# Performance work log

Hardware: AMD Instinct MI355X
Metric: run time of the kernel (lower is better)

## Reference

```python
import math
import jax
import jax.numpy as jnp
from jax import lax

D_MODEL = 1024
BATCH = 4
SEQ = 8192
DEPTH = 4
DEC_BATCH = 16
DEC_SEQ = 16
PAST_LEN = 2048

CHUNK = 64
N_MIXERS = 2
N_GDN = (DEPTH + 1) // 2
N_DIFF = DEPTH // 2
RMS_EPS = 1e-6
F32 = jnp.float32

GDN_HEADS = 8
GDN_DK = 128
GDN_DV = 128
GDN_QK_WIDTH = GDN_HEADS * GDN_DK
GDN_WIDTH = GDN_HEADS * GDN_DV
CONV_WIDTH = 4
GDN_CONV_CH = 2 * GDN_QK_WIDTH + GDN_WIDTH
GDN_IN = GDN_CONV_CH + GDN_WIDTH + 2 * GDN_HEADS

DIFF_HEADS = 8
DIFF_QK_DIM = 64
DIFF_V_DIM = 2 * DIFF_QK_DIM
DIFF_QK_WIDTH = DIFF_HEADS * 2 * DIFF_QK_DIM
DIFF_WIDTH = DIFF_HEADS * DIFF_V_DIM
DIFF_IN = 2 * DIFF_QK_WIDTH + 2 * DIFF_WIDTH
Q_BLOCK = 128
ROPE_THETA = 10000.0


def rmsnorm(x, w):
    xf = x.astype(F32)
    y = xf * lax.rsqrt(jnp.mean(xf * xf, axis=-1, keepdims=True) + RMS_EPS)
    return (y * w.astype(F32)).astype(x.dtype)


def l2norm(x):
    return x * lax.rsqrt(jnp.sum(x * x, axis=-1, keepdims=True) + 1e-6)


def rope(x, pos):
    half = x.shape[-1] // 2
    inv = 1.0 / (ROPE_THETA ** (jnp.arange(half, dtype=F32) / half))
    ang = pos.astype(F32)[:, None] * inv[None, :]
    cos = jnp.cos(ang)[None, :, None, :]
    sin = jnp.sin(ang)[None, :, None, :]
    xf = x.astype(F32)
    x1, x2 = xf[..., :half], xf[..., half:]
    return jnp.concatenate([x1 * cos - x2 * sin, x2 * cos + x1 * sin], axis=-1).astype(x.dtype)


def causal_conv(u, buf, w):
    T = u.shape[1]
    full = jnp.concatenate([buf, u], axis=1)
    y = full[:, 0:T] * w[0]
    for j in range(1, CONV_WIDTH):
        y = y + full[:, j:j + T] * w[j]
    return jax.nn.silu(y), full[:, -(CONV_WIDTH - 1):]


def gdn_chunked(q, k, v, g, beta, s0, chunk):
    B, T, H, _ = q.shape
    dv = v.shape[-1]
    n = T // chunk

    def blocks(a):
        return jnp.swapaxes(a.reshape((B, n, chunk, H) + a.shape[3:]), 2, 3)

    q, k, v, g, beta = blocks(q), blocks(k), blocks(v), blocks(g), blocks(beta)
    G = jnp.cumsum(g, axis=-1)
    idx = jnp.arange(chunk)
    incl = idx[:, None] >= idx[None, :]
    strict = idx[:, None] > idx[None, :]
    decay = jnp.exp(jnp.where(incl, G[..., :, None] - G[..., None, :], -jnp.inf))
    kb = k * beta[..., None]
    A = jnp.where(strict, jnp.einsum("bnhid,bnhjd->bnhij", kb, k) * decay, 0.0)
    eye = jnp.eye(chunk, dtype=q.dtype)
    rhs = jnp.concatenate([v * beta[..., None], kb * jnp.exp(G)[..., None]], axis=-1)
    sol = lax.linalg.triangular_solve(eye + A, rhs, left_side=True, lower=True, unit_diagonal=True)
    u_intra, w = sol[..., :dv], sol[..., dv:]
    qk = jnp.einsum("bnhid,bnhjd->bnhij", q, k) * decay
    qg = q * jnp.exp(G)[..., None]
    kd = k * jnp.exp(G[..., -1:] - G)[..., None]
    g_last = jnp.exp(G[..., -1])

    def step(s, xs):
        u_i, w_i, qk_i, qg_i, kd_i, gl_i = xs
        u = u_i - jnp.einsum("bhcd,bhde->bhce", w_i, s)
        o = jnp.einsum("bhcd,bhde->bhce", qg_i, s) + jnp.einsum("bhij,bhje->bhie", qk_i, u)
        s = s * gl_i[..., None, None] + jnp.einsum("bhcd,bhce->bhde", kd_i, u)
        return s, o

    xs = (jnp.moveaxis(u_intra, 1, 0), jnp.moveaxis(w, 1, 0), jnp.moveaxis(qk, 1, 0),
          jnp.moveaxis(qg, 1, 0), jnp.moveaxis(kd, 1, 0), jnp.moveaxis(g_last, 1, 0))
    s_final, o = lax.scan(step, s0, xs)
    o = jnp.swapaxes(jnp.moveaxis(o, 0, 1), 2, 3).reshape(B, T, H, dv)
    return o, s_final


def gdn_mixer(h, conv_buf, s0, w_in, conv_w, a_log, dt_bias, o_norm, w_out):
    B, T, _ = h.shape
    proj = h @ w_in
    i1 = GDN_CONV_CH
    i2 = i1 + GDN_WIDTH
    i3 = i2 + GDN_HEADS
    qkv, z, a, b = proj[..., :i1], proj[..., i1:i2], proj[..., i2:i3], proj[..., i3:]
    qkv_c, new_buf = causal_conv(qkv, conv_buf, conv_w)
    qkv_c = qkv_c.astype(F32)
    q = l2norm(qkv_c[..., :GDN_QK_WIDTH].reshape(B, T, GDN_HEADS, GDN_DK)) * (GDN_DK ** -0.5)
    k = l2norm(qkv_c[..., GDN_QK_WIDTH:2 * GDN_QK_WIDTH].reshape(B, T, GDN_HEADS, GDN_DK))
    v = qkv_c[..., 2 * GDN_QK_WIDTH:].reshape(B, T, GDN_HEADS, GDN_DV)
    g = -jnp.exp(a_log.astype(F32)) * jax.nn.softplus(a.astype(F32) + dt_bias.astype(F32))
    beta = jax.nn.sigmoid(b.astype(F32))
    o, s_new = gdn_chunked(q, k, v, g, beta, s0.astype(F32), min(CHUNK, T))
    o = rmsnorm(o, o_norm) * jax.nn.silu(z.astype(F32).reshape(B, T, GDN_HEADS, GDN_DV))
    y = o.reshape(B, T, GDN_WIDTH).astype(h.dtype) @ w_out
    return y, new_buf, s_new.astype(s0.dtype)


def diff_project(h, w_in, pos):
    B, T, _ = h.shape
    proj = h @ w_in
    i1 = DIFF_QK_WIDTH
    i2 = 2 * DIFF_QK_WIDTH
    i3 = i2 + DIFF_WIDTH
    q = rope(proj[..., :i1].reshape(B, T, 2 * DIFF_HEADS, DIFF_QK_DIM), pos)
    k = rope(proj[..., i1:i2].reshape(B, T, 2 * DIFF_HEADS, DIFF_QK_DIM), pos)
    q = q.reshape(B, T, DIFF_HEADS, 2, DIFF_QK_DIM)
    k = k.reshape(B, T, DIFF_HEADS, 2, DIFF_QK_DIM)
    v = proj[..., i2:i3].reshape(B, T, DIFF_HEADS, DIFF_V_DIM)
    z = proj[..., i3:]
    return q, k, v, z


def diff_lambda(lq1, lk1, lq2, lk2, lam_init):
    return (jnp.exp(jnp.sum(lq1.astype(F32) * lk1.astype(F32)))
            - jnp.exp(jnp.sum(lq2.astype(F32) * lk2.astype(F32))) + lam_init)


def diff_attend(q, k, v, lam, mask):
    s = jnp.einsum("bqhcd,bkhcd->bhcqk", q.astype(F32) * (DIFF_QK_DIM ** -0.5), k.astype(F32))
    if mask is not None:
        s = jnp.where(mask, s, -jnp.inf)
    p = jax.nn.softmax(s, axis=-1)
    a = p[:, :, 0] - lam * p[:, :, 1]
    return jnp.einsum("bhqk,bkhe->bqhe", a, v.astype(F32))


def diff_attend_prompt(q, k, v, lam):
    B, T = q.shape[:2]
    nb = T // Q_BLOCK
    qb = jnp.swapaxes(q.reshape(B, nb, Q_BLOCK, DIFF_HEADS, 2, DIFF_QK_DIM), 0, 1)
    key_chunk = jnp.arange(T) // CHUNK

    def block(args):
        q_blk, bi = args
        q_chunk = (bi * Q_BLOCK + jnp.arange(Q_BLOCK)) // CHUNK
        mask = key_chunk[None, :] <= q_chunk[:, None]
        return diff_attend(q_blk, k, v, lam, mask)

    o = lax.map(block, (qb, jnp.arange(nb)))
    return jnp.swapaxes(o, 0, 1).reshape(B, T, DIFF_HEADS, DIFF_V_DIM)


def diff_output(o, z, subln, lam_init, w_out, dtype):
    B, T = o.shape[:2]
    o = rmsnorm(o, subln) * (1.0 - lam_init)
    o = o.reshape(B, T, DIFF_WIDTH) * jax.nn.silu(z.astype(F32))
    return o.astype(dtype) @ w_out


def trunk(x, c, pos, conv_bufs, gdn_states, past_k, past_v, p):
    B, T, _ = x.shape
    c_act = jax.nn.silu(c.astype(F32))
    states, convs, ks, vs = [], [], [], []
    for i in range(DEPTH):
        j = i // N_MIXERS
        ada = c_act @ p["w_ada"][i].astype(F32) + p["b_ada"][i].astype(F32)
        shift, scale, gate = jnp.split(ada[:, None, :], 3, axis=-1)
        h = (rmsnorm(x, p["norm_pre"][i]).astype(F32) * (1.0 + scale) + shift).astype(x.dtype)
        if i % N_MIXERS == 0:
            out, buf, st = gdn_mixer(h, conv_bufs[j], gdn_states[j], p["w_in_gdn"][j], p["conv_gdn"][j],
                                     p["a_log_gdn"][j], p["dt_bias_gdn"][j], p["onorm_gdn"][j],
                                     p["w_out_gdn"][j])
            convs.append(buf)
            states.append(st)
        else:
            lam_init = 0.8 - 0.6 * math.exp(-0.3 * i)
            lam = diff_lambda(p["lam_q1"][j], p["lam_k1"][j], p["lam_q2"][j], p["lam_k2"][j], lam_init)
            q, k, v, z = diff_project(h, p["w_in_diff"][j], pos)
            if past_k is None:
                o = diff_attend_prompt(q, k, v, lam)
            else:
                k_all = jnp.concatenate([past_k[j].reshape(B, -1, DIFF_HEADS, 2, DIFF_QK_DIM), k], axis=1)
                v_all = jnp.concatenate([past_v[j], v], axis=1)
                o = diff_attend(q, k_all, v_all, lam, None)
            out = diff_output(o, z, p["subln_diff"][j], lam_init, p["w_out_diff"][j], x.dtype)
            ks.append(k.reshape(B, T, DIFF_HEADS, 2 * DIFF_QK_DIM))
            vs.append(v)
        x = x + (gate * rmsnorm(out, p["norm_post"][i]).astype(F32)).astype(x.dtype)
    return x, jnp.stack(states), jnp.stack(convs), jnp.stack(ks), jnp.stack(vs)


def setup_inputs(seed: int = 0) -> dict:
    key = jax.random.key(seed)
    ks = iter(jax.random.split(key, 32))

    def nrm(shape, s=1.0):
        return jax.random.normal(next(ks), shape, F32) * s

    def unif(shape, lo, hi):
        return jax.random.uniform(next(ks), shape, F32, lo, hi)

    dt = jnp.exp(unif((N_GDN, GDN_HEADS), math.log(1e-3), math.log(1e-1)))
    return {
        "x_prompt": nrm((BATCH, SEQ, D_MODEL)),
        "x_sample": nrm((DEC_BATCH, DEC_SEQ, D_MODEL)),
        "c_prompt": nrm((BATCH, D_MODEL)),
        "c_sample": nrm((DEC_BATCH, D_MODEL)),
        "state_gdn": nrm((N_GDN, DEC_BATCH, GDN_HEADS, GDN_DK, GDN_DV), 0.1),
        "cache_conv": nrm((N_GDN, DEC_BATCH, CONV_WIDTH - 1, GDN_CONV_CH)),
        "cache_k": nrm((N_DIFF, DEC_BATCH, PAST_LEN, DIFF_HEADS, 2 * DIFF_QK_DIM)),
        "cache_v": nrm((N_DIFF, DEC_BATCH, PAST_LEN, DIFF_HEADS, DIFF_V_DIM)),
        "norm_pre": 1.0 + nrm((DEPTH, D_MODEL), 0.02),
        "norm_post": 1.0 + nrm((DEPTH, D_MODEL), 0.02),
        "w_ada": nrm((DEPTH, D_MODEL, 3 * D_MODEL), 0.5 * D_MODEL ** -0.5),
        "b_ada": nrm((DEPTH, 3 * D_MODEL), 0.02),
        "w_in_gdn": nrm((N_GDN, D_MODEL, GDN_IN), D_MODEL ** -0.5),
        "conv_gdn": nrm((N_GDN, CONV_WIDTH, GDN_CONV_CH), CONV_WIDTH ** -0.5),
        "a_log_gdn": jnp.log(unif((N_GDN, GDN_HEADS), 1.0, 16.0)),
        "dt_bias_gdn": dt + jnp.log(-jnp.expm1(-dt)),
        "onorm_gdn": 1.0 + nrm((N_GDN, GDN_DV), 0.02),
        "w_out_gdn": nrm((N_GDN, GDN_WIDTH, D_MODEL), GDN_WIDTH ** -0.5),
        "w_in_diff": nrm((N_DIFF, D_MODEL, DIFF_IN), D_MODEL ** -0.5),
        "lam_q1": nrm((N_DIFF, DIFF_QK_DIM), 0.1),
        "lam_k1": nrm((N_DIFF, DIFF_QK_DIM), 0.1),
        "lam_q2": nrm((N_DIFF, DIFF_QK_DIM), 0.1),
        "lam_k2": nrm((N_DIFF, DIFF_QK_DIM), 0.1),
        "subln_diff": 1.0 + nrm((N_DIFF, DIFF_V_DIM), 0.02),
        "w_out_diff": nrm((N_DIFF, DIFF_WIDTH, D_MODEL), DIFF_WIDTH ** -0.5),
    }


# ... rest of the reference not shown
```

## Files before the change

kernel.hip:

```cpp
#include <hip/hip_runtime.h>
#include <hip/hip_cooperative_groups.h>
#include <cstdio>
namespace cg = cooperative_groups;

#define DI __device__ __forceinline__
#define LAS __attribute__((address_space(3)))
typedef unsigned short bf16_t;
typedef short bf16x8 __attribute__((ext_vector_type(8)));
typedef short s16x4 __attribute__((ext_vector_type(4)));
typedef float f32x2 __attribute__((ext_vector_type(2)));
typedef float f32x4 __attribute__((ext_vector_type(4)));
typedef float f32x16 __attribute__((ext_vector_type(16)));
typedef unsigned u32x2 __attribute__((ext_vector_type(2)));
typedef unsigned u32x4 __attribute__((ext_vector_type(4)));
typedef __bf16 bf16x2_t __attribute__((ext_vector_type(2)));

#define REP_G1 1
#define REP_SCAN 1
#define REP_ATTN 1
#define REP_GIN 1
#define REP_GOUT 1
#define REP_PREP 1
DI int opaque_i(int v) { asm volatile("" : "+s"(v)); return v; }
constexpr int D = 1024, TP = 8192, BP = 4, BS = 16, TS = 16, PAST = 2048;
constexpr int MP = BP * TP, MS = BS * TS, M = MP + MS, NB = BP + BS;
constexpr int NPROJ = 4096;
constexpr int KSROWS = 2112;
constexpr int NITEM_P = 4096, NITEM = 4224;
constexpr size_t ITEM_BYTES = 90112;
constexpr float RMS_EPS = 1e-6f;
constexpr float QSCALE = 0.125f * 1.4426950408889634f;

constexpr size_t OFF_Y = 0;
constexpr size_t OFF_STP = (size_t)M * D;
constexpr size_t OFF_CVP = OFF_STP + 2ull * 4 * 8 * 128 * 128;
constexpr size_t OFF_KP = OFF_CVP + 2ull * 4 * 3 * 3072;
constexpr size_t OFF_VP = OFF_KP + 2ull * MP * 1024;
constexpr size_t OFF_STS = OFF_VP + 2ull * MP * 1024;
constexpr size_t OFF_CVS = OFF_STS + 2ull * 16 * 8 * 128 * 128;
constexpr size_t OFF_KSO = OFF_CVS + 2ull * 16 * 3 * 3072;
constexpr size_t OFF_VSO = OFF_KSO + 2ull * MS * 1024;

constexpr size_t WS_WING = 0;
constexpr size_t WS_WOUTG = WS_WING + 2ull * 4096 * 1024 * 2;
constexpr size_t WS_WIND = WS_WOUTG + 2ull * 1024 * 1024 * 2;
constexpr size_t WS_WOUTD = WS_WIND + 2ull * 4096 * 1024 * 2;
constexpr size_t WS_ADA = WS_WOUTD + 2ull * 1024 * 1024 * 2;
constexpr size_t WS_ROPE = WS_ADA + 4ull * NB * 3072 * 4;
constexpr size_t WS_AB = WS_ROPE + 8208ull * 64 * 4;
constexpr size_t WS_GL = WS_AB + (size_t)M * 16 * 4;
constexpr size_t WS_HBUF = WS_GL + 32768;
constexpr size_t WS_ORAW = WS_HBUF + (size_t)M * 1024 * 2;
constexpr size_t WS_PROJ = WS_ORAW + 256;
constexpr size_t WS_R1 = WS_PROJ + (size_t)M * 4096 * 2;
constexpr size_t WS_KS = WS_R1;
constexpr size_t WS_VS = WS_KS + 16ull * KSROWS * 1024 * 2;
constexpr size_t WS_KH = WS_VS + 16ull * KSROWS * 1024 * 2;
constexpr size_t WS_VH = WS_KH + (size_t)MP * 1024 * 2;
constexpr size_t WS_END = WS_R1 + (size_t)NITEM * ITEM_BYTES;

constexpr int LDS_BYTES = 131072;

struct Params { const float* in[25]; float* out; unsigned char* ws; };

DI float bf2f(bf16_t v) { return __uint_as_float(((unsigned)v) << 16); }
DI unsigned pk2(float a, float b) { f32x2 v = {a, b}; bf16x2_t r = __builtin_convertvector(v, bf16x2_t); return __builtin_bit_cast(unsigned, r); }
DI bf16_t f2bf(float a) { return (bf16_t)(pk2(a, 0.f) & 0xffffu); }
template <int CTRL> DI float dppf(float v) { return __builtin_bit_cast(float, __builtin_amdgcn_update_dpp(0, __builtin_bit_cast(int, v), CTRL, 0xf, 0xf, true)); }
DI float row_sum16(float v) { v += dppf<0x128>(v); v += dppf<0x124>(v); v += dppf<0x122>(v); v += dppf<0x121>(v); return v; }
DI float wave_sum(float v) { v = row_sum16(v); v += __shfl_xor(v, 16); v += __shfl_xor(v, 32); return v; }
DI float readlane_f(float v, int l) { return __builtin_bit_cast(float, __builtin_amdgcn_readlane(__builtin_bit_cast(int, v), l)); }
DI float siluf(float x) { return x * __builtin_amdgcn_rcpf(1.f + __expf(-x)); }
DI int ppos(int idx) { const int d5 = idx & 31; return (idx & ~31) | (((d5 >> 2) & 3) << 3) | ((d5 >> 4) << 2) | (d5 & 3); }
DI int perm64(int ls) { return (ls & 15) | (((ls >> 4) & 1) << 5) | (((ls >> 5) & 1) << 4); }
DI void unpack8(const u32x4 v, float (&o)[8]) {
#pragma unroll
    for (int i = 0; i < 4; ++i) { o[2 * i] = __uint_as_float(v[i] << 16); o[2 * i + 1] = __uint_as_float(v[i] & 0xffff0000u); }
}
DI void g2l16(const void* gptr, unsigned lds_addr) {
    asm volatile("s_mov_b32 m0, %1\n\ts_nop 0\n\tglobal_load_lds_dwordx4 %0, off" :: "v"(gptr), "s"(lds_addr) : "memory", "m0");
}
DI unsigned lds_u32(LAS unsigned char* p) { return (unsigned)(size_t)p; }
#define MFMA16(a, b, c) __builtin_amdgcn_mfma_f32_16x16x32_bf16((a), (b), (c), 0, 0, 0)
#define MFMA32(a, b, c) __builtin_amdgcn_mfma_f32_32x32x16_bf16((a), (b), (c), 0, 0, 0)

namespace pg8 {
constexpr int BM = 256, BK = 64, HALF = 128, HTB = HALF * BK * 2, STAGE_BYTES = 8 * HTB, NXCD = 8, WGM = 8;
DI int lds_byte(int r, int c) { const int st = (r >> 4) * 2 + (c >> 5), rr = r & 15, cc = c & 31, ob = rr * 64 + cc * 2; return st * 1024 + (ob ^ (((ob >> 9) & 1) << 5)); }
DI void stage_rc(int b, int& R, int& C) { const int st = b / 1024, sb = b % 1024, swz = sb ^ (((sb >> 9) & 1) << 5); R = (st >> 1) * 16 + swz / 64; C = (st & 1) * 32 + (swz % 64) / 2; }
struct Unit { int pm, pn; };
struct Gemm { const bf16_t* A; const bf16_t* Bt; int M, N, K; };
struct StaticOrder {
    int nM, nN, nwg, G, c;
    DI void init(int M_, int N_, int G_, int c_) { nM = M_ / BM; nN = N_ / BM; nwg = nM * nN; G = G_; c = c_; }
    DI bool next(int i, Unit& u) const {
        const long L = (long)i * G + c; if (L >= nwg) return false;
        int wgid = (int)L; { const int q = nwg / NXCD, r = nwg % NXCD, xcd = wgid % NXCD, off = wgid / NXCD; wgid = (xcd < r ? xcd * (q + 1) : r * (q + 1) + (xcd - r) * q) + off; }
        const int nig = WGM * nN, gid = wgid / nig, fm = gid * WGM, gsz = (nM - fm) < WGM ? (nM - fm) : WGM;
        u.pm = fm + ((wgid % nig) % gsz); u.pn = (wgid % nig) / gsz; return true;
    }
};

template <class Epi>
DI void gemm_phase(LAS unsigned char* lds, const Gemm g, const StaticOrder& S, const Epi& E) {
    int tid_ = threadIdx.x; asm volatile("" : "+v"(tid_)); const int tid = tid_, wid = __builtin_amdgcn_readfirstlane(tid >> 6), lane = tid & 63, wr = wid >> 2, wc = wid & 3, fr = lane & 15, fq = lane >> 4;
    const int K = g.K, nt = K / BK;
    unsigned voffA[2];
#pragma unroll
    for (int i = 0; i < 2; ++i) { int R, C; stage_rc(tid * 16 + i * 8192, R, C); voffA[i] = (unsigned)(R * K + C) * 2u; }
    const size_t kstep = (size_t)(BK * 2);
    const size_t hstep = (size_t)HALF * K * 2;
    const size_t tstep = 2 * hstep;
    const unsigned ldsw = (unsigned)wid * 1024u;
    const int aoff = lds_byte(wr * 64 + fr, fq * 8), boff = lds_byte(wc * 32 + fr, fq * 8);
#define PG8_SA(b, h) (((b) * 2 + (h)) * HTB)
#define PG8_SB(b, h) ((4 + (b) * 2 + (h)) * HTB)
#define PG8_STAGE(bufoff, gbase) do { _Pragma("unroll") for (int _i = 0; _i < 2; ++_i) \
        __builtin_amdgcn_global_load_lds((const unsigned*)((const char*)(gbase) + voffA[_i]), (LAS unsigned*)(lds + (bufoff) + ldsw + _i * 8192), 16, 0, 0); } while (0)
#define PG8_LDA(dst, b, h) do { _Pragma("unroll") for (int m = 0; m < 4; ++m) _Pragma("unroll") for (int k = 0; k < 2; ++k) dst[m][k] = *(const LAS bf16x8*)(lds + PG8_SA(b, h) + aoff + m * 2048 + k * 1024); } while (0)
#define PG8_LDB(dst, b, h) do { _Pragma("unroll") for (int n = 0; n < 2; ++n) _Pragma("unroll") for (int k = 0; k < 2; ++k) dst[n][k] = *(const LAS bf16x8*)(lds + PG8_SB(b, h) + boff + n * 2048 + k * 1024); } while (0)
#define PG8_MMA(ai, bj, At, Bt) do { __builtin_amdgcn_s_setprio(1); _Pragma("unroll") for (int m = 0; m < 4; ++m) _Pragma("unroll") for (int n = 0; n < 2; ++n) _Pragma("unroll") for (int k = 0; k < 2; ++k) \
        acc[ai][bj][m][n] = __builtin_amdgcn_mfma_f32_16x16x32_bf16(Bt[n][k], At[m][k], acc[ai][bj][m][n], 0, 0, 0); __builtin_amdgcn_s_setprio(0); } while (0)
#define PG8_WAIT_V(n) asm volatile("s_waitcnt vmcnt(" #n ")" ::: "memory")
#define PG8_WAIT_L(n) asm volatile("s_waitcnt lgkmcnt(" #n ")" ::: "memory")
#define PG8_BAR __builtin_amdgcn_s_barrier()
#define PG8_SCHED __builtin_amdgcn_sched_barrier(0)
    Unit cur, nxt; int ui = 0;
    if (!S.next(0, cur)) return;
    f32x4 acc[2][2][4][2];
#pragma unroll
    for (int a = 0; a < 2; ++a)
#pragma unroll
        for (int b = 0; b < 2; ++b)
#pragma unroll
            for (int m = 0; m < 4; ++m)
#pragma unroll
                for (int n = 0; n < 2; ++n) acc[a][b][m][n] = (f32x4){0.f, 0.f, 0.f, 0.f};
    bf16x8 At[4][2], B0[2][2], B1[2][2];
    const char* cA = (const char*)g.A + (size_t)cur.pm * tstep; const char* cB = (const char*)g.Bt + (size_t)cur.pn * tstep;
    PG8_STAGE(PG8_SB(0, 0), cB); PG8_STAGE(PG8_SA(0, 0), cA); PG8_STAGE(PG8_SB(0, 1), cB + hstep); PG8_STAGE(PG8_SA(0, 1), cA + hstep);
    if (wr == 1) PG8_BAR;
    PG8_WAIT_V(4); PG8_BAR;
    PG8_STAGE(PG8_SB(1, 0), cB + kstep); PG8_STAGE(PG8_SA(1, 0), cA + kstep); PG8_STAGE(PG8_SB(1, 1), cB + hstep + kstep);
    PG8_WAIT_V(6); PG8_BAR;
    for (;;) {
        const bool has_next = S.next(ui + 1, nxt);
        const char* nA = has_next ? (const char*)g.A + (size_t)nxt.pm * tstep : cA; const char* nB = has_next ? (const char*)g.Bt + (size_t)nxt.pn * tstep : cB;
        for (int t = 0; t < nt; t += 2) {
            const bool last = (t == nt - 2);
            const char* a1 = cA + (size_t)(t + 1) * kstep;
            const char* a2 = last ? nA : cA + (size_t)(t + 2) * kstep; const char* b2 = last ? nB : cB + (size_t)(t + 2) * kstep;
            const char* a3 = a2 + kstep; const char* b3 = b2 + kstep;
            PG8_LDB(B0, 0, 0); PG8_SCHED; PG8_LDA(At, 0, 0); PG8_STAGE(PG8_SA(1, 1), a1 + hstep);
            PG8_WAIT_L(8); PG8_BAR; PG8_WAIT_L(0); PG8_MMA(0, 0, At, B0); PG8_BAR; PG8_SCHED;
            PG8_LDB(B1, 0, 1); PG8_STAGE(PG8_SB(0, 0), b2);
            PG8_BAR; PG8_WAIT_L(0); PG8_MMA(0, 1, At, B1); PG8_BAR;
            PG8_LDA(At, 0, 1); PG8_STAGE(PG8_SA(0, 0), a2);
            PG8_BAR; PG8_WAIT_L(0); PG8_MMA(1, 0, At, B0); PG8_BAR; PG8_SCHED;
            PG8_STAGE(PG8_SB(0, 1), b2 + hstep);
            PG8_WAIT_V(6); PG8_BAR; PG8_MMA(1, 1, At, B1); PG8_BAR;
            PG8_LDB(B0, 1, 0); PG8_SCHED; PG8_LDA(At, 1, 0); PG8_STAGE(PG8_SA(0, 1), a2 + hstep);
            PG8_WAIT_L(8); PG8_BAR; PG8_WAIT_L(0); PG8_MMA(0, 0, At, B0); PG8_BAR; PG8_SCHED;
            PG8_LDB(B1, 1, 1); PG8_STAGE(PG8_SB(1, 0), b3);
            PG8_BAR; PG8_WAIT_L(0); PG8_MMA(0, 1, At, B1); PG8_BAR;
            PG8_LDA(At, 1, 1); PG8_STAGE(PG8_SA(1, 0), a3);
            PG8_BAR; PG8_WAIT_L(0); PG8_MMA(1, 0, At, B0); PG8_BAR; PG8_SCHED;
            PG8_STAGE(PG8_SB(1, 1), b3 + hstep);
            PG8_WAIT_V(6); PG8_BAR; PG8_MMA(1, 1, At, B1); PG8_BAR;
        }
        E(acc, cur, wr, wc, fr, fq);
        if (!has_next) break;
#pragma unroll
        for (int a = 0; a < 2; ++a)
#pragma unroll
            for (int b = 0; b < 2; ++b)
#pragma unroll
                for (int m = 0; m < 4; ++m)
#pragma unroll
                    for (int n = 0; n < 2; ++n) acc[a][b][m][n] = (f32x4){0.f, 0.f, 0.f, 0.f};
        cur = nxt; cA = nA; cB = nB; ++ui;
    }
    PG8_WAIT_V(0);
    if (wr == 0) PG8_BAR;
    PG8_BAR;
#undef PG8_SA
#undef PG8_SB
#undef PG8_STAGE
#undef PG8_LDA
#undef PG8_LDB
#undef PG8_MMA
#undef PG8_WAIT_V
#undef PG8_WAIT_L
#undef PG8_BAR
#undef PG8_SCHED
}
}

struct EpiGdnIn {
    bf16_t* proj; float* conv_p; float* conv_s;
    DI void operator()(const f32x4 (&acc)[2][2][4][2], const pg8::Unit& u, int wr, int wc, int fr, int fq) const {
        const int row0 = u.pm * 256 + wr * 64 + fr, col0 = u.pn * 256 + wc * 32 + 4 * fq;
#pragma unroll
        for (int ai = 0; ai < 2; ++ai)
#pragma unroll
            for (int m = 0; m < 4; ++m) {
                const int r = row0 + ai * 128 + m * 16;
                bf16_t* rowp = proj + (size_t)r * NPROJ + col0;
                bool tail; float* cp;
                if (r < MP) { const int t = r & (TP - 1), b = r >> 13; tail = t >= TP - 3; cp = conv_p + (size_t)(b * 3 + (t - (TP - 3))) * 3072; }
                else { const int rs = r - MP, t = rs & 15, b = rs >> 4; tail = t >= TS - 3; cp = conv_s + (size_t)(b * 3 + (t - (TS - 3))) * 3072; }
#pragma unroll
                for (int bj = 0; bj < 2; ++bj)
#pragma unroll
                    for (int n = 0; n < 2; ++n) {
// ... 694 lines not shown
    int tid_ = threadIdx.x; asm volatile("" : "+v"(tid_)); const int tid = tid_, wid = __builtin_amdgcn_readfirstlane(tid >> 6), lane = tid & 63, G = gridDim.x;
    unsigned char* ws = P.ws;
    const int j = layer >> 1;
    const int comp = wid >> 2, rg = wid & 3, r32 = lane & 31, h2 = lane >> 5;
    const bf16_t* proj = (const bf16_t*)(ws + WS_PROJ);
    bf16_t* OB = (bf16_t*)(ws + WS_HBUF);
    const float lam_init = 0.8f - 0.6f * expf(-0.3f * (float)layer);
    float lam;
    {
        float d1 = 0.f, d2 = 0.f;
        for (int i = 0; i < 64; ++i) { d1 += P.in[19][j * 64 + i] * P.in[20][j * 64 + i]; d2 += P.in[21][j * 64 + i] * P.in[22][j * 64 + i]; }
        lam = expf(d1) - expf(d2) + lam_init;
    }
    const float* subln = P.in[23] + j * 128;
    constexpr int TB = 32768;
    const int vb = (G % 8 == 0) ? (blockIdx.x % 8) * (G / 8) + blockIdx.x / 8 : blockIdx.x;
    const int nrounds = (G == 256) ? 9 : (2176 + G - 1) / G;
#define ATT_WAITV(n) asm volatile("s_waitcnt vmcnt(" #n ")" ::: "memory")
#define ATT_BAR() do { asm volatile("" ::: "memory"); __builtin_amdgcn_s_barrier(); asm volatile("" ::: "memory"); } while (0)
    for (int k = 0; k < nrounds; ++k) {
        int id;
        if (G == 256) {
            if (k < 8) { const int xcd = vb >> 5, idx = vb & 31; const int seq = xcd * 4 + (k >> 1); const int qt = (k & 1) ? idx : (63 - idx); id = seq * 64 + qt; }
            else { if (vb >= 128) break; id = 2048 + vb; }
        } else { id = vb + k * G; if (id >= 2176) break; }
        int h, qrow0, nt_all, nt_mine, last_valid; const int kvstride = 128; const bf16_t* Kp; const bf16_t* Vp; bool sample;
        if (id < 2048) {
            const int seq = id >> 6, qt = id & 63, b = seq >> 3; h = seq & 7; sample = false;
            qrow0 = b * TP + 128 * qt + 32 * rg; nt_all = 2 * qt + 2; nt_mine = (rg < 2) ? 2 * qt + 1 : 2 * qt + 2; last_valid = 64 * nt_mine;
            Kp = (const bf16_t*)(ws + WS_KH) + (size_t)seq * TP * 128; Vp = (const bf16_t*)(ws + WS_VH) + (size_t)seq * TP * 128;
        } else {
            const int s = id - 2048, b = s >> 3; h = s & 7; sample = true;
            qrow0 = MP + b * TS; nt_all = 34; nt_mine = (rg == 0) ? 34 : 0; last_valid = PAST + TS;
            Kp = (const bf16_t*)(ws + WS_KS) + (size_t)s * KSROWS * 128; Vp = (const bf16_t*)(ws + WS_VS) + (size_t)s * KSROWS * 128;
        }
        bf16x8 qf[4];
        {
            const int qr = qrow0 + (sample ? (r32 & 15) : r32);
            const bf16_t* qp = proj + (size_t)qr * NPROJ + h * 128 + comp * 64 + 8 * h2;
#pragma unroll
            for (int s = 0; s < 4; ++s) qf[s] = *(const bf16x8*)(qp + 16 * s);
        }
        f32x16 O[4];
#pragma unroll
        for (int et = 0; et < 4; ++et)
#pragma unroll
            for (int i = 0; i < 16; ++i) O[et][i] = 0.f;
        float m = -INFINITY, l = 0.f;
        bf16x8 pf[2][2];
#pragma unroll
        for (int a = 0; a < 2; ++a)
#pragma unroll
            for (int c2 = 0; c2 < 2; ++c2) pf[a][c2] = (bf16x8){0, 0, 0, 0, 0, 0, 0, 0};
        f32x16 sA0, sA1, sB0, sB1;
        const bf16_t* gsrc;
        {
            const int rowl = lane >> 4, c = lane & 15;
            const int row0 = 16 * (wid & 3) + rowl;
            const int lc = (wid < 4) ? (c ^ (row0 & 15)) : (c ^ ((row0 & 3) << 2));
            gsrc = ((wid < 4) ? Kp : Vp) + (size_t)row0 * kvstride + lc * 8;
        }
#define ATT_G2L(kt, bufi) do { _Pragma("unroll") for (int _i = 0; _i < 4; ++_i) { \
            const bf16_t* _s = gsrc + (size_t)(64 * (kt) + 4 * _i) * kvstride; \
            if (wid < 4) _s += (((lane & 15) ^ ((16 * (wid & 3) + 4 * _i + (lane >> 4)) & 15)) - ((lane & 15) ^ ((16 * (wid & 3) + (lane >> 4)) & 15))) * 8; \
            g2l16(_s, lds_u32(lds + (bufi) * TB + (4 * wid + _i) * 1024)); } } while (0)
        asm volatile("" :: "v"(qf[0]), "v"(qf[1]), "v"(qf[2]), "v"(qf[3]));
        __syncthreads();
        ATT_G2L(0, 0);
        if (nt_all > 1) { ATT_G2L(1, 1); ATT_WAITV(4); } else { ATT_WAITV(0); }
        ATT_BAR();
        {
            const int koff = r32 * 256, t = ((comp * 8 + h2) ^ (r32 & 15)) << 4;
            att_s(lds + koff, t, qf, sA0, sA1);
        }
#define ATT_ITER(KT, sC0, sC1, sN0, sN1, EDGE) do { \
            const int kt = (KT); \
            int lo_ = lane; asm volatile("" : "+v"(lo_)); \
            const int r32_ = lo_ & 31, h2_ = lo_ >> 5, q4_ = (lo_ & 15) >> 2, p4_ = lo_ & 3, blk_ = (lo_ >> 4) & 1; \
            const int koff_ = r32_ * 256, t_ = ((comp * 8 + h2_) ^ (r32_ & 15)) << 4; \
            const int voff_ = (4 * h2_ + q4_) * 256 + (2 * blk_ + (p4_ >> 1)) * 16 + (p4_ & 1) * 8; \
            ATT_WAITV(0); ATT_BAR(); \
            if (kt + 2 < nt_all) ATT_G2L(kt + 2, (kt + 2) & 3); \
            att_s(lds + ((kt + 1) & 3) * TB + koff_, t_, qf, sN0, sN1); \
            if (!(EDGE) || kt >= 1) att_pv(lds + ((kt - 1) & 3) * TB + 16384 + voff_, q4_, O, pf); \
            const float alpha = att_softmax<EDGE>(sC0, sC1, m, l, pf, h2_, last_valid - 64 * kt); \
            asm volatile("" :: "v"(l), "v"(pf[0][0]), "v"(pf[0][1]), "v"(pf[1][0]), "v"(pf[1][1]));     \
            _Pragma("unroll") for (int _g = 0; _g < 24; ++_g) { __builtin_amdgcn_sched_group_barrier(0x008, 1, 0); __builtin_amdgcn_sched_group_barrier(0x002, 7, 0); } \
            if (__any(alpha != 1.f)) { \
                _Pragma("unroll") for (int et = 0; et < 4; ++et) _Pragma("unroll") for (int i = 0; i < 16; ++i) O[et][i] *= alpha; } \
            } while (0)
        {
            const int npairs = nt_all >> 1;
            ATT_ITER(0, sA0, sA1, sB0, sB1, true);
            ATT_ITER(1, sB0, sB1, sA0, sA1, true);
            for (int pp = 1; pp < npairs - 1; ++pp) {
                ATT_ITER(2 * pp, sA0, sA1, sB0, sB1, false);
                ATT_ITER(2 * pp + 1, sB0, sB1, sA0, sA1, false);
            }
            if (npairs > 1) {
                ATT_ITER(nt_all - 2, sA0, sA1, sB0, sB1, true);
                ATT_ITER(nt_all - 1, sB0, sB1, sA0, sA1, true);
            }
        }
        {
            const int lt = nt_all - 1;
            const int h2b = lane >> 5, q4 = (lane & 15) >> 2, p4 = lane & 3, blk = (lane >> 4) & 1;
            const int voff = (4 * h2b + q4) * 256 + (2 * blk + (p4 >> 1)) * 16 + (p4 & 1) * 8;
            att_pv(lds + (lt & 3) * TB + 16384 + voff, q4, O, pf);
        }
        __syncthreads();
#undef ATT_ITER
#undef ATT_G2L
        const float lt = l + __shfl_xor(l, 32);
        const float inv = (nt_mine > 0) ? 1.f / lt : 0.f;
        LAS float* XO = (LAS float*)lds;
        if (comp == 1) {
            const float sc = inv * lam;
#pragma unroll
            for (int et = 0; et < 4; ++et)
#pragma unroll
                for (int i = 0; i < 16; ++i) XO[(rg * 128 + 32 * et + (i & 3) + 8 * (i >> 2) + 4 * h2) * 32 + r32] = O[et][i] * sc;
        }
        __syncthreads();
        if (comp == 0 && nt_mine > 0) {
            float ss = 0.f;
#pragma unroll
            for (int et = 0; et < 4; ++et)
#pragma unroll
                for (int i = 0; i < 16; ++i) { const float v = O[et][i] * inv - XO[(rg * 128 + 32 * et + (i & 3) + 8 * (i >> 2) + 4 * h2) * 32 + r32]; O[et][i] = v; ss += v * v; }
            ss += __shfl_xor(ss, 32);
            const float rstd = rsqrtf(ss * (1.f / 128.f) + RMS_EPS) * (1.f - lam_init);
            const bool rvalid = sample ? (r32 < TS) : true;
            const int row = qrow0 + r32;
            if (rvalid) {
#pragma unroll
                for (int et = 0; et < 4; ++et)
#pragma unroll
                    for (int g4 = 0; g4 < 4; ++g4) {
                        const int e0 = 32 * et + 8 * g4 + 4 * h2;
                        const u32x2 zz = *(const u32x2*)(proj + (size_t)row * NPROJ + 3072 + h * 128 + e0);
                        const f32x4 sl = *(const f32x4*)(subln + e0);
                        const float z0 = __uint_as_float(zz.x << 16), z1 = __uint_as_float(zz.x & 0xffff0000u), z2 = __uint_as_float(zz.y << 16), z3 = __uint_as_float(zz.y & 0xffff0000u);
                        u32x2 w;
                        w.x = pk2(O[et][4 * g4] * rstd * sl[0] * siluf(z0), O[et][4 * g4 + 1] * rstd * sl[1] * siluf(z1));
                        w.y = pk2(O[et][4 * g4 + 2] * rstd * sl[2] * siluf(z2), O[et][4 * g4 + 3] * rstd * sl[3] * siluf(z3));
                        *(u32x2*)(OB + (size_t)row * 1024 + h * 128 + e0) = w;
                    }
            }
        }
        __syncthreads();
    }
}

typedef const __attribute__((address_space(4))) Params* CParP;
#define LOADP() Params P; { CParP kp_ = KP; asm volatile("" : "+s"(kp_)); P = *kp_; } unsigned char* ws = P.ws; (void)ws
__global__ void __launch_bounds__(512, 2) fwd_megakernel(Params Pin) {
#if defined(__HIP_DEVICE_COMPILE__)
    extern __shared__ __attribute__((aligned(16))) unsigned char lds_raw[];
    LAS unsigned char* lds = (LAS unsigned char*)lds_raw;
    cg::grid_group grid = cg::this_grid();
    const CParP KP = (CParP)__builtin_amdgcn_kernarg_segment_ptr();
    for (int rep = opaque_i(REP_PREP); rep > 0; --rep) { LOADP(); phase_prep(P, lds); }
    grid.sync();
    for (int layer = 0; layer < 4; ++layer) {
        const int j = layer >> 1;
        { LOADP(); phase_elem(P, lds, layer); }
        grid.sync();
        for (int rep = opaque_i(REP_GIN); rep > 0; --rep) {
            LOADP();
            pg8::StaticOrder S; S.init(M, NPROJ, gridDim.x, blockIdx.x);
            pg8::Gemm g;
            g.A = (const bf16_t*)(ws + WS_HBUF); g.M = M; g.N = NPROJ; g.K = 1024;
            if (!(layer & 1)) {
                g.Bt = (const bf16_t*)(ws + WS_WING) + (size_t)j * 4096 * 1024;
                EpiGdnIn E; E.proj = (bf16_t*)(ws + WS_PROJ); E.conv_p = P.out + OFF_CVP + (size_t)j * 4 * 3 * 3072; E.conv_s = P.out + OFF_CVS + (size_t)j * 16 * 3 * 3072;
                pg8::gemm_phase(lds, g, S, E);
            } else {
                g.Bt = (const bf16_t*)(ws + WS_WIND) + (size_t)j * 4096 * 1024;
                EpiDiffIn E; E.proj = (bf16_t*)(ws + WS_PROJ);
                E.k_p = P.out + OFF_KP + (size_t)j * MP * 1024; E.v_p = P.out + OFF_VP + (size_t)j * MP * 1024;
                E.k_s = P.out + OFF_KSO + (size_t)j * MS * 1024; E.v_s = P.out + OFF_VSO + (size_t)j * MS * 1024;
                E.ks = (bf16_t*)(ws + WS_KS); E.vs = (bf16_t*)(ws + WS_VS); E.kh = (bf16_t*)(ws + WS_KH); E.vh = (bf16_t*)(ws + WS_VH); E.rope = (const float*)(ws + WS_ROPE);
                pg8::gemm_phase(lds, g, S, E);
            }
        }
        grid.sync();
        if (!(layer & 1)) {
            for (int rep = opaque_i(REP_G1); rep > 0; --rep) { LOADP(); phase_g1(P, lds, layer); }
            grid.sync();
            for (int rep = opaque_i(REP_SCAN); rep > 0; --rep) { LOADP(); phase_scan(P, lds, layer); }
        } else {
            for (int rep = opaque_i(REP_ATTN); rep > 0; --rep) { LOADP(); phase_attn(P, lds, layer); }
        }
        grid.sync();
        for (int rep = opaque_i(REP_GOUT); rep > 0; --rep) {
            LOADP();
            pg8::StaticOrder S; S.init(M, 1024, gridDim.x, blockIdx.x);
            pg8::Gemm g;
            g.A = (const bf16_t*)(ws + WS_HBUF); g.M = M; g.N = 1024; g.K = 1024;
            g.Bt = (const bf16_t*)(ws + ((layer & 1) ? WS_WOUTD : WS_WOUTG)) + (size_t)j * 1024 * 1024;
            EpiOut E; E.C = (float*)(ws + WS_PROJ);
            pg8::gemm_phase(lds, g, S, E);
        }
        grid.sync();
    }
    { LOADP(); phase_elem(P, lds, 4); }
#endif
}

extern "C" void kernel_launch(void* const* d_in, const int* in_sizes, int n_in, void* d_out, int out_size, void* d_ws, size_t ws_size, hipStream_t stream) {
    static int grid_blocks = 0;
    if (!grid_blocks) {
        int dev = 0, cus = 0, per_cu = 0;
        hipGetDevice(&dev);
        hipDeviceGetAttribute(&cus, hipDeviceAttributeMultiprocessorCount, dev);
        hipFuncSetAttribute((const void*)fwd_megakernel, hipFuncAttributeMaxDynamicSharedMemorySize, LDS_BYTES);
        hipOccupancyMaxActiveBlocksPerMultiprocessor(&per_cu, (const void*)fwd_megakernel, 512, LDS_BYTES);
        if (per_cu < 1) per_cu = 1;
        grid_blocks = cus * per_cu;
        if (ws_size < WS_END) fprintf(stderr, "kernel_launch: workspace too small: %zu < %zu\n", ws_size, (size_t)WS_END);
    }
    Params p{};
    for (int i = 0; i < 25; ++i) p.in[i] = (const float*)d_in[i];
    p.out = (float*)d_out; p.ws = (unsigned char*)d_ws;
    void* args[] = {&p};
    hipError_t e = hipLaunchCooperativeKernel((const void*)fwd_megakernel, dim3(grid_blocks), dim3(512), args, LDS_BYTES, stream);
    if (e != hipSuccess) fprintf(stderr, "cooperative launch failed: %s (grid %d)\n", hipGetErrorString(e), grid_blocks);
}
```

Baseline: 7.003 ms.

## Replace cooperative grid.sync with hierarchical per-XCD atomic barrier

Swaps most cooperative-groups grid barriers for a custom two-level barrier. Blocks first arrive on a per-XCD counter, then one representative per XCD arrives on a top-level counter, and the release is broadcast back through per-XCD generation words. The aim is to cut contention and latency from every block hitting a single global atomic. In exchange it adds a registration step at kernel start, a memset before each launch, extra LDS, and spin-loop timeouts that could hide deadlocks or break correctness if the counts are wrong.

```diff
diff --git a/kernel.hip b/kernel.hip
--- a/kernel.hip
+++ b/kernel.hip
@@ -49,6 +49,7 @@
 constexpr size_t WS_ROPE = WS_ADA + 4ull * NB * 3072 * 4;
 constexpr size_t WS_AB = WS_ROPE + 8208ull * 64 * 4;
 constexpr size_t WS_GL = WS_AB + (size_t)M * 16 * 4;
+constexpr size_t WS_BAR = WS_GL + 17408;
 constexpr size_t WS_HBUF = WS_GL + 32768;
 constexpr size_t WS_ORAW = WS_HBUF + (size_t)M * 1024 * 2;
 constexpr size_t WS_PROJ = WS_ORAW + 256;
@@ -59,7 +60,7 @@
 constexpr size_t WS_VH = WS_KH + (size_t)MP * 1024 * 2;
 constexpr size_t WS_END = WS_R1 + (size_t)NITEM * ITEM_BYTES;
 
-constexpr int LDS_BYTES = 131072;
+constexpr int LDS_BYTES = 131072 + 16;
 
 struct Params { const float* in[25]; float* out; unsigned char* ws; };
 
@@ -1060,6 +1061,62 @@
     }
 }
 
+
+#define XB_TMO      128
+#define XB_XCNT(j)  (256  + 64 * (j))
+#define XB_XSUB(j)  (1280 + 64 * (j))
+#define XB_XGEN(j)  (2304 + 64 * (j))
+#define XB_TOP      3328
+#define XB_TOPGEN   3392
+#define XCD_BAR_WORDS 3456
+#define XB_SPIN_CAP (1u << 18)
+DI unsigned xb_ld(unsigned* p)              { return __hip_atomic_load(p, __ATOMIC_RELAXED, __HIP_MEMORY_SCOPE_AGENT); }
+DI unsigned xb_add(unsigned* p, unsigned v) { return __hip_atomic_fetch_add(p, v, __ATOMIC_RELAXED, __HIP_MEMORY_SCOPE_AGENT); }
+DI unsigned xb_xcc_id() { return (unsigned)__builtin_amdgcn_s_getreg((3 << 11) | 20) & 0xFu; }
+#define XB_SPIN(cond, bar) do { unsigned _sp = 0; while (cond) { __builtin_amdgcn_s_sleep(1); \
+    if ((++_sp & 255u) == 0u) { if (xb_ld(&(bar)[XB_TMO])) break; if (_sp > XB_SPIN_CAP) { atomicAdd(&(bar)[XB_TMO], 1u); break; } } } } while (0)
+DI void xcd_barrier_complete(unsigned* bar, unsigned x, unsigned& nloc, unsigned& nx) {
+    const unsigned G = gridDim.x * gridDim.y * gridDim.z;
+    unsigned sum, cnt, mine, sp = 0u;
+    for (;;) {
+        sum = 0u; cnt = 0u; mine = 0u;
+#pragma unroll
+        for (unsigned j = 0; j < 16; ++j) { const unsigned c = xb_ld(&bar[XB_XCNT(j)]); sum += c; cnt += (c > 0u) ? 1u : 0u; mine = (j == x) ? c : mine; }
+        if (sum == G) break;
+        __builtin_amdgcn_s_sleep(1);
+        if ((++sp & 255u) == 0u) { if (xb_ld(&bar[XB_TMO])) break; if (sp > XB_SPIN_CAP) { atomicAdd(&bar[XB_TMO], 1u); break; } }
+    }
+    nloc = mine > 0u ? mine : 1u; nx = cnt > 0u ? cnt : 1u;
+}
+DI void xcd_barrier(unsigned* bar, volatile LAS unsigned* st) {
+    asm volatile("s_waitcnt vmcnt(0)" ::: "memory");
+    __syncthreads();
+    if (threadIdx.x == 0) {
+        const unsigned x = xb_xcc_id();
+        __builtin_amdgcn_s_waitcnt(0);
+        unsigned nloc = st[0], nx = st[1];
+        if (nloc == 0u) { xcd_barrier_complete(bar, x, nloc, nx); st[0] = nloc; st[1] = nx; }
+        const unsigned old = xb_add(&bar[XB_XSUB(x)], 1u);
+        const unsigned gen = old / nloc;
+        if (old + 1u == (gen + 1u) * nloc) {
+            __builtin_amdgcn_fence(__ATOMIC_RELEASE, "agent");
+            asm volatile("s_waitcnt vmcnt(0)" ::: "memory");
+            const unsigned og = xb_add(&bar[XB_TOP], 1u);
+            const unsigned tg = og / nx;
+            if (og + 1u == (tg + 1u) * nx) xb_add(&bar[XB_TOPGEN], 1u);
+            else XB_SPIN(xb_ld(&bar[XB_TOPGEN]) == tg, bar);
+            __builtin_amdgcn_fence(__ATOMIC_ACQUIRE, "agent");
+            xb_add(&bar[XB_XGEN(x)], 1u);
+            asm volatile("s_waitcnt vmcnt(0)" ::: "memory");
+        } else {
+            XB_SPIN(xb_ld(&bar[XB_XGEN(x)]) == gen, bar);
+            __builtin_amdgcn_fence(__ATOMIC_ACQUIRE, "agent");
+            asm volatile("s_waitcnt vmcnt(0)" ::: "memory");
+        }
+    }
+    __syncthreads();
+}
+
 typedef const __attribute__((address_space(4))) Params* CParP;
 #define LOADP() Params P; { CParP kp_ = KP; asm volatile("" : "+s"(kp_)); P = *kp_; } unsigned char* ws = P.ws; (void)ws
 __global__ void __launch_bounds__(512, 2) fwd_megakernel(Params Pin) {
@@ -1068,12 +1125,17 @@
     LAS unsigned char* lds = (LAS unsigned char*)lds_raw;
     cg::grid_group grid = cg::this_grid();
     const CParP KP = (CParP)__builtin_amdgcn_kernarg_segment_ptr();
+    volatile LAS unsigned* xst = (volatile LAS unsigned*)(lds + 131072);
+    if (threadIdx.x == 0) { xst[0] = 0u; xst[1] = 0u; }
+    __syncthreads();
+    { LOADP(); if (threadIdx.x == 0) (void)xb_add(&((unsigned*)(ws + WS_BAR))[XB_XCNT(xb_xcc_id())], 1u); }
+#define GRID_BAR() do { LOADP(); xcd_barrier((unsigned*)(ws + WS_BAR), xst); } while (0)
     for (int rep = opaque_i(REP_PREP); rep > 0; --rep) { LOADP(); phase_prep(P, lds); }
     grid.sync();
     for (int layer = 0; layer < 4; ++layer) {
         const int j = layer >> 1;
         { LOADP(); phase_elem(P, lds, layer); }
-        grid.sync();
+        GRID_BAR();
         for (int rep = opaque_i(REP_GIN); rep > 0; --rep) {
             LOADP();
             pg8::StaticOrder S; S.init(M, NPROJ, gridDim.x, blockIdx.x);
@@ -1092,15 +1154,15 @@
                 pg8::gemm_phase(lds, g, S, E);
             }
         }
-        grid.sync();
+        GRID_BAR();
         if (!(layer & 1)) {
             for (int rep = opaque_i(REP_G1); rep > 0; --rep) { LOADP(); phase_g1(P, lds, layer); }
-            grid.sync();
+            GRID_BAR();
             for (int rep = opaque_i(REP_SCAN); rep > 0; --rep) { LOADP(); phase_scan(P, lds, layer); }
         } else {
             for (int rep = opaque_i(REP_ATTN); rep > 0; --rep) { LOADP(); phase_attn(P, lds, layer); }
         }
-        grid.sync();
+        GRID_BAR();
         for (int rep = opaque_i(REP_GOUT); rep > 0; --rep) {
             LOADP();
             pg8::StaticOrder S; S.init(M, 1024, gridDim.x, blockIdx.x);
@@ -1110,7 +1172,7 @@
             EpiOut E; E.C = (float*)(ws + WS_PROJ);
             pg8::gemm_phase(lds, g, S, E);
         }
-        grid.sync();
+        GRID_BAR();
     }
     { LOADP(); phase_elem(P, lds, 4); }
 #endif
@@ -1128,6 +1190,7 @@
         grid_blocks = cus * per_cu;
         if (ws_size < WS_END) fprintf(stderr, "kernel_launch: workspace too small: %zu < %zu\n", ws_size, (size_t)WS_END);
     }
+    hipMemsetAsync((unsigned char*)d_ws + WS_BAR, 0, XCD_BAR_WORDS * sizeof(unsigned), stream);
     Params p{};
     for (int i = 0; i < 25; ++i) p.in[i] = (const float*)d_in[i];
     p.out = (float*)d_out; p.ws = (unsigned char*)d_ws;
```

Result: faster. 6.680 ms (-4.6%).
